# Kernel tuning notes

Hardware: AMD Instinct MI355X
Metric: run time of the kernel (lower is better)

## Reference

```python
import math
import jax, jax.numpy as jnp
from jax import lax
import numpy as np

D_MODEL = 2048
BATCH = 2
SEQ = 4096
DEPTH = 2

HEAD_DIM = 128
ROPE_THETA = 10000.0
Q_BLK = 128
NSA_HEADS = 8
NSA_KV_HEADS = 2
NSA_GROUP = NSA_HEADS // NSA_KV_HEADS
CMP_LEN = 32
CMP_STRIDE = 16
SEL_LEN = 64
SEL_TOPK = 16
WIN = 512
SEL_FORCE = 1.0e4
SB_HEADS = 8
DIFF_HEADS = 8
LAMBDA_STD = 0.1
N_EVEN = (DEPTH + 1) // 2
N_ODD = DEPTH // 2
DEEPNORM_ALPHA = (2.0 * DEPTH) ** 0.25
DEEPNORM_BETA = (8.0 * DEPTH) ** -0.25
LN_EPS = 1e-5
RMS_EPS = 1e-5
A_Q = NSA_HEADS * HEAD_DIM
A_KV = NSA_KV_HEADS * HEAD_DIM
A_GATES = 3 * NSA_HEADS
B_W = SB_HEADS * HEAD_DIM
EVEN_SIZES = (A_Q, A_KV, A_KV, A_KV, A_KV, A_KV, A_KV, A_GATES, A_Q, B_W, B_W, B_W, B_W)
EVEN_IN = A_Q + 6 * A_KV + A_GATES + A_Q + 4 * B_W
EVEN_OUT = A_Q + B_W
C_W = DIFF_HEADS * 2 * HEAD_DIM
ODD_SIZES = (C_W, C_W, C_W, C_W)
ODD_IN = 4 * C_W
ODD_OUT = C_W


def _split(h, sizes):
    offs = np.cumsum(np.array(sizes))[:-1].tolist()
    return jnp.split(h, offs, axis=-1)


def _rope_tables(seq):
    pos = jnp.arange(seq, dtype=jnp.float32)
    inv = ROPE_THETA ** (-jnp.arange(0, HEAD_DIM, 2, dtype=jnp.float32) / HEAD_DIM)
    ang = pos[:, None] * inv[None, :]
    return jnp.cos(ang), jnp.sin(ang)


def _rope(x, cos, sin):
    xf = x.astype(jnp.float32)
    x1, x2 = jnp.split(xf, 2, axis=-1)
    c = cos[None, :, None, :]
    s = sin[None, :, None, :]
    return jnp.concatenate([x1 * c - x2 * s, x2 * c + x1 * s], axis=-1).astype(x.dtype)


def _layer_norm(x, g, b):
    xf = x.astype(jnp.float32)
    mu = jnp.mean(xf, axis=-1, keepdims=True)
    var = jnp.mean(jnp.square(xf - mu), axis=-1, keepdims=True)
    y = (xf - mu) * lax.rsqrt(var + LN_EPS) * g.astype(jnp.float32) + b.astype(jnp.float32)
    return y.astype(x.dtype)


def _masked_softmax(s, mask):
    s = jnp.where(mask, s.astype(jnp.float32), -jnp.inf)
    m = jnp.max(s, axis=-1, keepdims=True)
    m = jnp.where(jnp.isfinite(m), m, 0.0)
    e = jnp.exp(s - m)
    den = jnp.sum(e, axis=-1, keepdims=True)
    return e / jnp.where(den > 0.0, den, 1.0)


def _nsa_compress(kv, pe, w1, w2):
    b, s, hk, d = kv.shape
    n_sub = CMP_LEN // CMP_STRIDE
    chunks = kv.reshape(b, s // CMP_STRIDE, CMP_STRIDE, hk, d)
    n_cmp = s // CMP_STRIDE - n_sub + 1
    blocks = jnp.concatenate([chunks[:, m:m + n_cmp] for m in range(n_sub)], axis=2)
    blocks = blocks + pe[None, None, :, None, :]
    flat = blocks.transpose(0, 1, 3, 2, 4).reshape(b, n_cmp, hk, CMP_LEN * d)
    return jax.nn.silu(flat @ w1) @ w2


def _nsa(q, kc, vc, ks, vs, kw, vw, gates, cos, sin, pe_k, pe_v, w1k, w2k, w1v, w2v):
    b, s = q.shape[0], q.shape[1]
    hk, g, d = NSA_KV_HEADS, NSA_GROUP, HEAD_DIM
    scale = HEAD_DIM ** -0.5
    t = jnp.arange(s)
    k_cmp = _nsa_compress(kc, pe_k, w1k, w2k)
    v_cmp = _nsa_compress(vc, pe_v, w1v, w2v)
    n_cmp = k_cmp.shape[1]
    qg = q.reshape(b, s, hk, g, d)
    sc = jnp.einsum('bthgd,bnhd->bhgtn', qg, k_cmp).astype(jnp.float32) * scale
    blk_end = jnp.arange(n_cmp) * CMP_STRIDE + CMP_LEN - 1
    p_cmp = _masked_softmax(sc, blk_end[None, :] <= t[:, None])
    o_cmp = jnp.einsum('bhgtn,bnhd->bthgd', p_cmp.astype(v_cmp.dtype), v_cmp)
    n_sel_blk = s // SEL_LEN
    c_start = jnp.arange(n_cmp) * CMP_STRIDE
    s_start = jnp.arange(n_sel_blk) * SEL_LEN
    overlap = ((c_start[:, None] < s_start[None, :] + SEL_LEN)
               & (c_start[:, None] + CMP_LEN > s_start[None, :])).astype(jnp.float32)
    imp = jnp.einsum('bhgtn,nj->bhtj', p_cmp, overlap)
    j_cur = t // SEL_LEN
    jj = jnp.arange(n_sel_blk)
    valid = jj[None, :] <= j_cur[:, None]
    forced = (jj[None, :] == 0) | (jj[None, :] == j_cur[:, None]) | (jj[None, :] == j_cur[:, None] - 1)
    score = jnp.where(forced, SEL_FORCE, jnp.where(valid, imp, -SEL_FORCE))
    n_sel = min(SEL_TOPK, n_sel_blk)
    _, idx = lax.top_k(score, n_sel)
    qr = _rope(q, cos, sin).reshape(b, s, hk, g, d).transpose(0, 2, 3, 1, 4)
    ks_b = _rope(ks, cos, sin).transpose(0, 2, 1, 3).reshape(b, hk, n_sel_blk, SEL_LEN, d)
    vs_b = vs.transpose(0, 2, 1, 3).reshape(b, hk, n_sel_blk, SEL_LEN, d)
    pad = ((0, 0), (0, 0), (WIN, 0), (0, 0))
    kw_p = jnp.pad(_rope(kw, cos, sin).transpose(0, 2, 1, 3), pad)
    vw_p = jnp.pad(vw.transpose(0, 2, 1, 3), pad)
    gather = jax.vmap(jax.vmap(lambda tab, ix: tab[ix]))

    def block(i):
        q0 = i * Q_BLK
        tq = q0 + jnp.arange(Q_BLK)
        qb = lax.dynamic_slice_in_dim(qr, q0, Q_BLK, axis=3)
        ib = lax.dynamic_slice_in_dim(idx, q0, Q_BLK, axis=2)
        kg = gather(ks_b, ib)
        vg = gather(vs_b, ib)
        s_sel = jnp.einsum('bhgqd,bhqnjd->bhgqnj', qb, kg).astype(jnp.float32) * scale
        pos = ib[..., None] * SEL_LEN + jnp.arange(SEL_LEN)
        m_sel = (pos <= tq[None, None, :, None, None]).reshape(b, hk, 1, Q_BLK, n_sel * SEL_LEN)
        p_sel = _masked_softmax(s_sel.reshape(b, hk, g, Q_BLK, n_sel * SEL_LEN), m_sel)
        p_sel = p_sel.reshape(b, hk, g, Q_BLK, n_sel, SEL_LEN).astype(vg.dtype)
        o_sel = jnp.einsum('bhgqnj,bhqnjd->bhgqd', p_sel, vg)
        kwb = lax.dynamic_slice_in_dim(kw_p, q0, WIN + Q_BLK, axis=2)
        vwb = lax.dynamic_slice_in_dim(vw_p, q0, WIN + Q_BLK, axis=2)
        spos = q0 - WIN + jnp.arange(WIN + Q_BLK)
        m_w = (spos[None, :] >= 0) & (spos[None, :] <= tq[:, None]) & (tq[:, None] - spos[None, :] < WIN)
        s_w = jnp.einsum('bhgqd,bhkd->bhgqk', qb, kwb).astype(jnp.float32) * scale
        p_w = _masked_softmax(s_w, m_w).astype(vwb.dtype)
        o_w = jnp.einsum('bhgqk,bhkd->bhgqd', p_w, vwb)
        return o_sel, o_w

    o_sel, o_win = lax.map(block, jnp.arange(s // Q_BLK))
    o_sel = o_sel.transpose(1, 0, 4, 2, 3, 5).reshape(b, s, hk, g, d)
    o_win = o_win.transpose(1, 0, 4, 2, 3, 5).reshape(b, s, hk, g, d)
    gt = jax.nn.sigmoid(gates.astype(jnp.float32)).reshape(b, s, hk, g, 3)
    o = gt[..., 0:1] * o_cmp + gt[..., 1:2] * o_sel + gt[..., 2:3] * o_win
    return o.reshape(b, s, hk * g * d).astype(q.dtype)


def _stick_breaking(q, k, v):
    b, s, h, d = q.shape
    scale = HEAD_DIM ** -0.5
    qh = q.transpose(0, 2, 1, 3)
    kh = k.transpose(0, 2, 1, 3)
    vh = v.transpose(0, 2, 1, 3)
    s_idx = jnp.arange(s)

    def block(i):
        q0 = i * Q_BLK
        tq = q0 + jnp.arange(Q_BLK)
        qb = lax.dynamic_slice_in_dim(qh, q0, Q_BLK, axis=2)
        z = jnp.einsum('bhqd,bhkd->bhqk', qb, kh).astype(jnp.float32) * scale
        mask = s_idx[None, :] < tq[:, None]
        log1m = jnp.where(mask, jax.nn.log_sigmoid(-z), 0.0)
        between = lax.cumsum(log1m, axis=3, reverse=True) - log1m
        a = jnp.where(mask, jnp.exp(jax.nn.log_sigmoid(z) + between), 0.0)
        return jnp.einsum('bhqk,bhkd->bhqd', a.astype(vh.dtype), vh)

    o = lax.map(block, jnp.arange(s // Q_BLK))
    return o.transpose(1, 0, 3, 2, 4).reshape(b, s, h * d)


def _diff_attn(q, k, v, lq1, lk1, lq2, lk2, gn_g, lambda_init, cos, sin):
    b, s = q.shape[0], q.shape[1]
    h, d = DIFF_HEADS, HEAD_DIM
    scale = HEAD_DIM ** -0.5
    qh = _rope(q.reshape(b, s, 2 * h, d), cos, sin).reshape(b, s, h, 2, d).transpose(0, 2, 3, 1, 4)
    kh = _rope(k.reshape(b, s, 2 * h, d), cos, sin).reshape(b, s, h, 2, d).transpose(0, 2, 3, 1, 4)
    vh = v.reshape(b, s, h, 2 * d).transpose(0, 2, 1, 3)
    lam = (jnp.exp(jnp.sum(lq1.astype(jnp.float32) * lk1.astype(jnp.float32)))
           - jnp.exp(jnp.sum(lq2.astype(jnp.float32) * lk2.astype(jnp.float32))) + lambda_init)
    s_idx = jnp.arange(s)

    def block(i):
        q0 = i * Q_BLK
        tq = q0 + jnp.arange(Q_BLK)
        qb = lax.dynamic_slice_in_dim(qh, q0, Q_BLK, axis=3)
        sc = jnp.einsum('bhcqd,bhckd->bhcqk', qb, kh).astype(jnp.float32) * scale
        p = _masked_softmax(sc, s_idx[None, :] <= tq[:, None])
        a = p[:, :, 0] - lam * p[:, :, 1]
        return jnp.einsum('bhqk,bhke->bhqe', a.astype(vh.dtype), vh)

    o = lax.map(block, jnp.arange(s // Q_BLK))
    o = o.transpose(1, 0, 3, 2, 4).reshape(b, s, h, 2 * d).astype(jnp.float32)
    o = o * lax.rsqrt(jnp.mean(jnp.square(o), axis=-1, keepdims=True) + RMS_EPS)
    o = o * gn_g.astype(jnp.float32).reshape(h, 2 * d) * (1.0 - lambda_init)
    return o.reshape(b, s, h * 2 * d).astype(q.dtype)


def _even_layer(x, w_in, pe_k, pe_v, w1k, w2k, w1v, w2v, w_out, ln_g, ln_b, cos, sin):
    b, s, _ = x.shape
    hproj = x @ w_in
    (qa, kc, vc, ks, vs, kw, vw, ga, gate_a, qb, kb, vb, gate_b) = _split(hproj, EVEN_SIZES)
    r = lambda t, hh: t.reshape(b, s, hh, HEAD_DIM)
    o_a = _nsa(r(qa, NSA_HEADS), r(kc, NSA_KV_HEADS), r(vc, NSA_KV_HEADS), r(ks, NSA_KV_HEADS),
               r(vs, NSA_KV_HEADS), r(kw, NSA_KV_HEADS), r(vw, NSA_KV_HEADS), ga, cos, sin,
               pe_k, pe_v, w1k, w2k, w1v, w2v) * jax.nn.silu(gate_a)
    o_b = _stick_breaking(r(qb, SB_HEADS), r(kb, SB_HEADS), r(vb, SB_HEADS)) * jax.nn.silu(gate_b)
    y = jnp.concatenate([o_a, o_b], axis=-1) @ w_out
    return _layer_norm(DEEPNORM_ALPHA * x + y, ln_g, ln_b)


def _odd_layer(x, w_in, lq1, lk1, lq2, lk2, gn_g, w_out, ln_g, ln_b, lambda_init, cos, sin):
    q, k, v, gate = _split(x @ w_in, ODD_SIZES)
    o = _diff_attn(q, k, v, lq1, lk1, lq2, lk2, gn_g, lambda_init, cos, sin) * jax.nn.silu(gate)
    return _layer_norm(DEEPNORM_ALPHA * x + o @ w_out, ln_g, ln_b)


def setup_inputs(seed: int = 0) -> dict:
    key = jax.random.key(seed)
    k = jax.random.split(key, 24)
    nrm = lambda kk, shape, sc: jax.random.normal(kk, shape, jnp.float32) * sc
    d = HEAD_DIM
    return {
        'x': nrm(k[0], (BATCH, SEQ, D_MODEL), 1.0),
        'ev_w_in': nrm(k[1], (N_EVEN, D_MODEL, EVEN_IN), D_MODEL ** -0.5),
# ... rest of the reference not shown
```

## Files before the change

kernel.hip:

```cpp
#include <hip/hip_runtime.h>
#include <hip/hip_cooperative_groups.h>
#include <cstdio>
#include <cstdint>
namespace cg = cooperative_groups;

#define LAS __attribute__((address_space(3)))
#define PG8_LAS LAS
#define DI __device__ __forceinline__
typedef unsigned short bf16_t;
typedef short bf16x8 __attribute__((ext_vector_type(8)));
typedef short s16x4 __attribute__((ext_vector_type(4)));
typedef float f32x2 __attribute__((ext_vector_type(2)));
typedef float f32x4 __attribute__((ext_vector_type(4)));
typedef float f32x16 __attribute__((ext_vector_type(16)));
typedef unsigned u32x2 __attribute__((ext_vector_type(2)));
typedef unsigned u32x4 __attribute__((ext_vector_type(4)));
typedef __bf16 bf16x2v __attribute__((ext_vector_type(2)));

DI int otid() { int t = threadIdx.x; asm volatile("" : "+v"(t)); return t; }
DI unsigned cvt2(float a, float b) { f32x2 v = {a, b}; bf16x2v r = __builtin_convertvector(v, bf16x2v); return __builtin_bit_cast(unsigned, r); }
DI float bf_lo(unsigned u) { return __uint_as_float(u << 16); }
DI float bf_hi(unsigned u) { return __uint_as_float(u & 0xffff0000u); }
DI float silu_f(float x) { return x / (1.0f + __expf(-x)); }
DI float sigmoid_f(float x) { return 1.0f / (1.0f + __expf(-x)); }
// ... 434 lines not shown
  } while (0)
DI void flash_pass(int tid, const bf16_t* Kg, int ldk, const bf16_t* Vg, int ldv, int tile0, int ntiles, LAS char* qs,
                   int klo, int khi, unsigned long long sel, f32x16 (&o)[4], float& m_run, float& l_run, LAS char* lds) {
  const int lane = tid & 63, r32 = lane & 31, hi = lane >> 5;
  const int first = tile0 * 64, last = (tile0 + ntiles - 1) * 64;
  Stage sA, sB;
  stage_load(tid, sA, Kg, ldk, Vg, ldv, first); stage_write(tid, sA, lds, 0);
  { const int k = first + 64; stage_load(tid, sA, Kg, ldk, Vg, ldv, k < last ? k : last); }
  { const int k = first + 128; stage_load(tid, sB, Kg, ldk, Vg, ldv, k < last ? k : last); }
  WBAR();
  for (int it = 0; it < ntiles; it += 2) {
    FP_COMPUTE(it, 0);
    stage_write(tid, sA, lds, 1);
    { const int k = first + (it + 3) * 64; stage_load(tid, sA, Kg, ldk, Vg, ldv, k < last ? k : last); }
    WBAR();
    if (it + 1 < ntiles) FP_COMPUTE(it + 1, 1);
    stage_write(tid, sB, lds, 0);
    { const int k = first + (it + 4) * 64; stage_load(tid, sB, Kg, ldk, Vg, ldv, k < last ? k : last); }
    WBAR();
  }
  __syncthreads();
}
constexpr int K2BUF = 8192, V2ROW = 576, V2BUF = 32 * V2ROW, LDS2_K0 = 0, LDS2_V0 = 2 * K2BUF;
struct Stage2 { bf16x8 k0, v0, v1; };
DI void stage2_load(int tid, Stage2& s, const bf16_t* __restrict__ Kg, int ldk, const bf16_t* __restrict__ Vg, int ldv, int key0) {
  s.k0 = *(const bf16x8*)(Kg + (size_t)(key0 + (tid >> 4)) * ldk + (tid & 15) * 8);
  const bf16_t* vp = Vg + (size_t)((tid >> 4) & 1) * SEQ * 128 + (tid & 15) * 8;
  s.v0 = *(const bf16x8*)(vp + (size_t)(key0 + (tid >> 5)) * ldv);
  s.v1 = *(const bf16x8*)(vp + (size_t)(key0 + 16 + (tid >> 5)) * ldv);
}
DI void stage2_write(int tid, const Stage2& s, LAS char* lds, int buf) {
  *(LAS bf16x8*)(lds + LDS2_K0 + buf * K2BUF + KSWZ(tid >> 4, (tid & 15) * 16)) = s.k0;
  *(LAS bf16x8*)(lds + LDS2_V0 + buf * V2BUF + (tid >> 5) * V2ROW + (tid & 31) * 16) = s.v0;
  *(LAS bf16x8*)(lds + LDS2_V0 + buf * V2BUF + (16 + (tid >> 5)) * V2ROW + (tid & 31) * 16) = s.v1;
}
#define F256_COMPUTE(IT, BUF) do { \
    const int hh = t - (IT) * 32; \
    f32x16 p0; for (int i = 0; i < 16; ++i) p0[i] = 0.f; \
    LAS char* Kb = lds + LDS2_K0 + (BUF) * K2BUF; \
    _Pragma("unroll") for (int d0 = 0; d0 < 8; ++d0) { const int cb = (d0 * 16 + hi * 8) * 2; const bf16x8 a0 = *(LAS bf16x8*)(Kb + KSWZ(r32, cb)); const bf16x8 qf = *(LAS bf16x8*)(qs + 1024 * d0); p0 = MFMA32(a0, qf, p0); } \
    if (!__all(hh >= 31)) { _Pragma("unroll") for (int r = 0; r < 16; ++r) p0[r] = crow(r, hi) <= hh ? p0[r] : NINF; } \
    float pm = p0[0]; \
    _Pragma("unroll") for (int r = 1; r < 16; ++r) pm = fmaxf(pm, p0[r]); \
    pm = pair_max(pm) * QK_C; \
    if (!__all(pm <= m_run + 8.0f)) { \
      const float mn = fmaxf(m_run, pm), alpha = __builtin_amdgcn_exp2f(m_run - mn); m_run = mn; l_run *= alpha; \
      _Pragma("unroll") for (int db = 0; db < 8; ++db) _Pragma("unroll") for (int r = 0; r < 16; ++r) o[db][r] *= alpha; } \
    const float nm = -m_run; float ls = 0.f; \
    _Pragma("unroll") for (int r = 0; r < 16; ++r) { p0[r] = __builtin_amdgcn_exp2f(fmaf(p0[r], QK_C, nm)); ls += p0[r]; } \
    l_run += ls; \
    bf16x8 pf[2]; pf[0] = pack8(p0, 0); pf[1] = pack8(p0, 8); \
    LAS char* vb = lds + LDS2_V0 + (BUF) * V2BUF + (4 * hi + q) * V2ROW + (16 * blk + 4 * pp) * 2; \
    _Pragma("unroll") for (int db = 0; db < 8; ++db) { \
      __builtin_amdgcn_sched_barrier(0); \
      _Pragma("unroll") for (int s2 = 0; s2 < 2; ++s2) { \
        const s16x4 lo = __builtin_amdgcn_ds_read_tr16_b64_v4i16((LAS s16x4*)(vb + (16 * s2) * V2ROW + 64 * db)); \
        const s16x4 h2 = __builtin_amdgcn_ds_read_tr16_b64_v4i16((LAS s16x4*)(vb + (16 * s2 + 8) * V2ROW + 64 * db)); \
        const bf16x8 vf = __builtin_shufflevector(lo, h2, 0, 1, 2, 3, 4, 5, 6, 7); \
        o[db] = MFMA32(vf, pf[s2], o[db]); } } \
    __builtin_amdgcn_sched_barrier(0); \
  } while (0)
DI void flash256_pass(int tid, const bf16_t* Kg, int ldk, const bf16_t* Vg, int ldv, int ntiles, LAS char* qs, int t, f32x16 (&o)[8], float& m_run, float& l_run, LAS char* lds) {
  const int lane = tid & 63, r32 = lane & 31, hi = lane >> 5;
  const int i16 = lane & 15, q = i16 >> 2, pp = i16 & 3, blk = (lane >> 4) & 1;
  const float NINF = -__builtin_inff();
  Stage2 sA, sB;
  const int last = (ntiles - 1) * 32;
  stage2_load(tid, sA, Kg, ldk, Vg, ldv, 0); stage2_write(tid, sA, lds, 0);
  stage2_load(tid, sA, Kg, ldk, Vg, ldv, 32);
  stage2_load(tid, sB, Kg, ldk, Vg, ldv, 64);
  WBAR();
  for (int it = 0; it < ntiles; it += 2) {
    F256_COMPUTE(it, 0);
    stage2_write(tid, sA, lds, 1);
    { const int k = (it + 3) * 32; stage2_load(tid, sA, Kg, ldk, Vg, ldv, k < last ? k : last); }
    WBAR();
    F256_COMPUTE(it + 1, 1);
    stage2_write(tid, sB, lds, 0);
    { const int k = (it + 4) * 32; stage2_load(tid, sB, Kg, ldk, Vg, ldv, k < last ? k : last); }
    WBAR();
  }
  __syncthreads();
}
#define LADD(ptr, v) __hip_atomic_fetch_add((ptr), (v), __ATOMIC_RELAXED, __HIP_MEMORY_SCOPE_WORKGROUP)
DI void cmp_importance(int tid, const bf16_t* Kg, int ntiles, LAS char* qs, int khi, float m_fin, float inv_l, int tl, LAS char* lds) {
  const int lane = tid & 63, r32 = lane & 31, hi = lane >> 5;
  LAS int* imp = (LAS int*)(lds + LDS_IMP) + tl * 65;
  const float NINF = -__builtin_inff();
  Stage st;
  stage_load(tid, st, Kg, 128, Kg, 128, 0); stage_write(tid, st, lds, 0); __syncthreads();
  for (int it = 0; it < ntiles; ++it) {
    const int key0 = it * 64, buf = it & 1;
    if (it + 1 < ntiles) stage_load(tid, st, Kg, 128, Kg, 128, key0 + 64);
    const int hh = khi - key0;
    if (__any(hh >= 0)) {
      f32x16 p0, p1; qkt(p0, p1, lds + LDS_K0 + buf * KBUF, qs, r32, hi);
#pragma unroll
      for (int r = 0; r < 16; ++r) { const int kk = crow(r, hi);
        p0[r] = kk <= hh ? __builtin_amdgcn_exp2f(fmaf(p0[r], QK_C, -m_fin)) * inv_l : 0.f;
        p1[r] = (kk + 32) <= hh ? __builtin_amdgcn_exp2f(fmaf(p1[r], QK_C, -m_fin)) * inv_l : 0.f; }
#pragma unroll
      for (int q = 0; q < 4; ++q) {
        const float a0 = (p0[4 * q] + p0[4 * q + 1]) + (p0[4 * q + 2] + p0[4 * q + 3]), a1 = (p1[4 * q] + p1[4 * q + 1]) + (p1[4 * q + 2] + p1[4 * q + 3]);
        const int g0 = 16 * it + 2 * q + hi, g1 = g0 + 8;
        LADD(imp + g0, (int)(a0 * 67108864.0f + 0.5f)); LADD(imp + g1, (int)(a1 * 67108864.0f + 0.5f));
        LADD(imp + g0 + 1, (int)(p0[4 * q + 3] * 67108864.0f + 0.5f));
        if (g1 + 1 < 64) LADD(imp + g1 + 1, (int)(p1[4 * q + 3] * 67108864.0f + 0.5f));
      }
    }
    if (it + 1 < ntiles) stage_write(tid, st, lds, buf ^ 1);
    __syncthreads();
  }
  (void)NINF;
}
DI void sb_pass(int tid, const bf16_t* Kg, int ldk, const bf16_t* Vg, int ldv, int tile_hi, LAS char* qs, int t, f32x16 (&o)[4], LAS char* lds) {
  const int lane = tid & 63, w = __builtin_amdgcn_readfirstlane(tid >> 6), r32 = lane & 31, hi = lane >> 5;
  LAS int* flags = (LAS int*)(lds + LDS_MISC);
  const float NINF = -__builtin_inff();
  float carry = 0.f;
  Stage st;
  stage_load(tid, st, Kg, ldk, Vg, ldv, tile_hi * 64); stage_write(tid, st, lds, 0); __syncthreads();
  for (int it = 0;; ++it) {
    const int tile = tile_hi - it, key0 = tile * 64, buf = it & 1;
    const bool more = tile > 0;
    if (more) stage_load(tid, st, Kg, ldk, Vg, ldv, key0 - 64);
    const int hh = t - 1 - key0;
    if (__any(hh >= 0)) {
      f32x16 p0, p1; qkt(p0, p1, lds + LDS_K0 + buf * KBUF, qs, r32, hi);
      float l0[16], l1[16];
#pragma unroll
      for (int r = 0; r < 16; ++r) { const int kk = crow(r, hi);
        { const float Z = p0[r] * QK_C; const float sp = fmaxf(Z, 0.f) + __builtin_amdgcn_logf(1.0f + __builtin_amdgcn_exp2f(-fabsf(Z))); const bool v = kk <= hh; l0[r] = v ? -sp : 0.f; p0[r] = v ? Z - sp : NINF; }
        { const float Z = p1[r] * QK_C; const float sp = fmaxf(Z, 0.f) + __builtin_amdgcn_logf(1.0f + __builtin_amdgcn_exp2f(-fabsf(Z))); const bool v = (kk + 32) <= hh; l1[r] = v ? -sp : 0.f; p1[r] = v ? Z - sp : NINF; } }
      float run = 0.f;
#pragma unroll
      for (int q = 3; q >= 0; --q) { const float A = (l1[4 * q] + l1[4 * q + 1]) + (l1[4 * q + 2] + l1[4 * q + 3]); const float Ap = __shfl_xor(A, 32, 64);
        const float T = carry + run + (hi == 0 ? Ap : 0.f);
        const float e2 = l1[4 * q + 3], e1 = e2 + l1[4 * q + 2], e0 = e1 + l1[4 * q + 1];
        p1[4 * q + 3] = __builtin_amdgcn_exp2f(p1[4 * q + 3] + T); p1[4 * q + 2] = __builtin_amdgcn_exp2f(p1[4 * q + 2] + T + e2);
        p1[4 * q + 1] = __builtin_amdgcn_exp2f(p1[4 * q + 1] + T + e1); p1[4 * q] = __builtin_amdgcn_exp2f(p1[4 * q] + T + e0);
        run += A + Ap; }
#pragma unroll
      for (int q = 3; q >= 0; --q) { const float A = (l0[4 * q] + l0[4 * q + 1]) + (l0[4 * q + 2] + l0[4 * q + 3]); const float Ap = __shfl_xor(A, 32, 64);
        const float T = carry + run + (hi == 0 ? Ap : 0.f);
        const float e2 = l0[4 * q + 3], e1 = e2 + l0[4 * q + 2], e0 = e1 + l0[4 * q + 1];
        p0[4 * q + 3] = __builtin_amdgcn_exp2f(p0[4 * q + 3] + T); p0[4 * q + 2] = __builtin_amdgcn_exp2f(p0[4 * q + 2] + T + e2);
        p0[4 * q + 1] = __builtin_amdgcn_exp2f(p0[4 * q + 1] + T + e1); p0[4 * q] = __builtin_amdgcn_exp2f(p0[4 * q] + T + e0);
        run += A + Ap; }
      carry += run;
      pv(o, lds + LDS_V0 + buf * VBUF, p0, p1, lane);
    }
    const int wdone = __all(carry < -150.0f) ? 1 : 0;
    if (lane == 0) flags[(it & 1) * 8 + w] = wdone;
    if (more) stage_write(tid, st, lds, buf ^ 1);
    __syncthreads();
    int alld = 1;
#pragma unroll
    for (int i = 0; i < 8; ++i) alld &= flags[(it & 1) * 8 + i];
    if (!more || alld) break;
  }
  __syncthreads();
}

DI int next_item(int* counter, LAS char* lds) {
  LAS int* slot = (LAS int*)(lds + LDS_MISC + 128);
  if (threadIdx.x == 0) *slot = atomicAdd(counter, 1);
// ... 7 lines not shown
}
#define ST_NEXT(ptr) do { (ptr) += 2048; asm volatile("" : "+v"(ptr)); } while (0)
DI void stash_set(float* st, const f32x16 (&o)[4], float sc) {
#pragma unroll
  for (int db = 0; db < 4; ++db)
#pragma unroll
    for (int q4 = 0; q4 < 4; ++q4) { f32x4 v = {o[db][4 * q4] * sc, o[db][4 * q4 + 1] * sc, o[db][4 * q4 + 2] * sc, o[db][4 * q4 + 3] * sc}; *(f32x4*)st = v; ST_NEXT(st); }
}
DI void stash_add(float* st, const f32x16 (&o)[4], float sc) {
#pragma unroll
  for (int db = 0; db < 4; ++db)
#pragma unroll
    for (int q4 = 0; q4 < 4; ++q4) { f32x4 v = *(const f32x4*)st; v[0] += o[db][4 * q4] * sc; v[1] += o[db][4 * q4 + 1] * sc; v[2] += o[db][4 * q4 + 2] * sc; v[3] += o[db][4 * q4 + 3] * sc; *(f32x4*)st = v; ST_NEXT(st); }
}
DI void nsa_item(const Params& p, int item, LAS char* lds, float* stash) {
  const int tid = otid(), w = __builtin_amdgcn_readfirstlane(tid >> 6), lane = tid & 63, r32 = lane & 31, hi = lane >> 5;
  const int jc = 63 - (item >> 2), b = (item >> 1) & 1, hk = item & 1, g = w & 3, qh = w >> 2;
  const int t0 = jc * 64, tl = 32 * qh + r32, t = t0 + tl, head = hk * 4 + g; const size_t row = (size_t)b * SEQ + t;
  const bf16_t* H0 = (const bf16_t*)(p.ws + OFF_E);
  const bf16_t* Qraw = (const bf16_t*)(p.ws + OFF_QRAW);
  const bf16_t* Kc = (const bf16_t*)(p.ws + OFF_KCMP) + (size_t)(b * 2 + hk) * 256 * 128; const bf16_t* Vc = (const bf16_t*)(p.ws + OFF_VCMP) + (size_t)(b * 2 + hk) * 256 * 128;
  bf16_t* Ocat = (bf16_t*)(p.ws + OFF_A);
  float* st = stash + (size_t)blockIdx.x * 32768 + tid * 4;
  const bf16_t* gap = HBLK(H0, NB0, b, 60) + (size_t)t * 128 + head * 3;
  const float g0 = sigmoid_f(bf_lo((unsigned)gap[0])), g1 = sigmoid_f(bf_lo((unsigned)gap[1])), g2 = sigmoid_f(bf_lo((unsigned)gap[2]));
  LAS int* imp = (LAS int*)(lds + LDS_IMP); LAS unsigned* msk = (LAS unsigned*)(lds + LDS_MASK);
  for (int i = tid; i < 64 * 65; i += 512) imp[i] = 0;
  if (tid < 128) msk[tid] = 0u;
  LAS char* qs = lds + LDS_Q + w * 8192 + lane * 16; f32x16 o[4]; float m_run, l_run;
  load_q(qs, Qraw + row * 1024 + head * 128 + 8 * hi);
  const int nmax = t >= 31 ? (t - 31) >> 4 : -1;
  const int ncm = (((t0 + 63 - 31) >> 4) >> 6) + 1;
  zero_o(o); m_run = -1e30f; l_run = 0.f;
  flash_pass(tid, Kc, 128, Vc, 128, 0, ncm, qs, 0, nmax, ~0ull, o, m_run, l_run, lds);
  { const float lt = pair_sum(l_run), inv = lt > 0.f ? 1.0f / lt : 0.f; stash_set(st, o, inv * g0);
    if (jc >= 16) cmp_importance(tid, Kc, ncm, qs, nmax, m_run, inv, tl, lds); }
  unsigned long long sel = ~0ull;
  if (jc >= 16) {
    __syncthreads();
#pragma unroll 1
    for (int qi = 0; qi < 8; ++qi) { const int q = 8 * w + qi, j = lane;
      const bool forced = j == 0 || j == jc || j == jc - 1; const int sc = forced ? 0x7fffffff : (j <= jc ? imp[q * 65 + j] : -1);
      int rank = 0;
#pragma unroll
      for (int j2 = 0; j2 < 64; ++j2) { const int s2 = __builtin_amdgcn_readlane(sc, j2); rank += (s2 > sc || (s2 == sc && j2 < j)) ? 1 : 0; }
      const unsigned long long m = __ballot(rank < 16 && j <= jc);
      if (lane == 0) { msk[2 * q] = (unsigned)m; msk[2 * q + 1] = (unsigned)(m >> 32); } }
    __syncthreads();
    sel = (unsigned long long)msk[2 * tl] | ((unsigned long long)msk[2 * tl + 1] << 32);
  }
  load_q(qs, HBLK(H0, NB0, b, head) + (size_t)t * 128 + 8 * hi);
  zero_o(o); m_run = -1e30f; l_run = 0.f;
  flash_pass(tid, HBLK(H0, NB0, b, 12 + hk), 128, HBLK(H0, NB0, b, 14 + hk), 128, 0, jc + 1, qs, 0, t, sel, o, m_run, l_run, lds);
  { const float lt = pair_sum(l_run), inv = lt > 0.f ? 1.0f / lt : 0.f; stash_add(st, o, inv * g1); }
  const int wt0 = jc >= 8 ? jc - 8 : 0;
  zero_o(o); m_run = -1e30f; l_run = 0.f;
  flash_pass(tid, HBLK(H0, NB0, b, 16 + hk), 128, HBLK(H0, NB0, b, 18 + hk), 128, wt0, jc - wt0 + 1, qs, t - 511, t, ~0ull, o, m_run, l_run, lds);
  { const float lt = pair_sum(l_run), inv = (lt > 0.f ? 1.0f / lt : 0.f) * g2;
    const bf16_t* gate = HBLK(H0, NB0, b, 20 + head) + (size_t)t * 128; bf16_t* dst = Ocat + row * DM + head * 128; const float* stp = st;
#pragma unroll
    for (int db = 0; db < 4; ++db)
#pragma unroll
      for (int q4 = 0; q4 < 4; ++q4) { const int d = 32 * db + 8 * q4 + 4 * hi; const u32x2 gv = *(const u32x2*)(gate + d); float v[4];
        const f32x4 sv = *(const f32x4*)stp; ST_NEXT(stp);
#pragma unroll
        for (int i = 0; i < 4; ++i) v[i] = sv[i] + o[db][4 * q4 + i] * inv;
        u32x2 ov; ov.x = cvt2(v[0] * silu_f(bf_lo(gv.x)), v[1] * silu_f(bf_hi(gv.x))); ov.y = cvt2(v[2] * silu_f(bf_lo(gv.y)), v[3] * silu_f(bf_hi(gv.y)));
        *(u32x2*)(dst + d) = ov; } }
}
DI void sb_item(const Params& p, int idx, LAS char* lds) {
  const int tid = otid(), w = __builtin_amdgcn_readfirstlane(tid >> 6), lane = tid & 63, r32 = lane & 31, hi = lane >> 5;
  const int qb = 15 - (idx >> 4), b = (idx >> 3) & 1, h = idx & 7, t = 256 * qb + 32 * w + r32; const size_t row = (size_t)b * SEQ + t;
  const bf16_t* H0 = (const bf16_t*)(p.ws + OFF_E); bf16_t* Ocat = (bf16_t*)(p.ws + OFF_A);
  LAS char* qs = lds + LDS_Q + w * 8192 + lane * 16; f32x16 o[4]; load_q(qs, HBLK(H0, NB0, b, 28 + h) + (size_t)t * 128 + 8 * hi); zero_o(o);
  sb_pass(tid, HBLK(H0, NB0, b, 36 + h), 128, HBLK(H0, NB0, b, 44 + h), 128, 4 * qb + 3, qs, t, o, lds);
  const bf16_t* gate = HBLK(H0, NB0, b, 52 + h) + (size_t)t * 128; bf16_t* dst = Ocat + row * DM + 1024 + h * 128;
#pragma unroll
  for (int db = 0; db < 4; ++db)
#pragma unroll
    for (int q4 = 0; q4 < 4; ++q4) { const int d = 32 * db + 8 * q4 + 4 * hi; const u32x2 gv = *(const u32x2*)(gate + d);
      u32x2 ov; ov.x = cvt2(o[db][4 * q4] * silu_f(bf_lo(gv.x)), o[db][4 * q4 + 1] * silu_f(bf_hi(gv.x))); ov.y = cvt2(o[db][4 * q4 + 2] * silu_f(bf_lo(gv.y)), o[db][4 * q4 + 3] * silu_f(bf_hi(gv.y)));
      *(u32x2*)(dst + d) = ov; }
}
DI void diff_item(const Params& p, int item, LAS char* lds) {
  const int tid = otid(), w = __builtin_amdgcn_readfirstlane(tid >> 6), lane = tid & 63, r32 = lane & 31, hi = lane >> 5;
  const int qb = 15 - (item >> 5), b = (item >> 4) & 1, h = (item >> 1) & 7, c = item & 1, t = 256 * qb + 32 * w + r32; const size_t row = (size_t)b * SEQ + t;
  const bf16_t* H1 = (const bf16_t*)(p.ws + OFF_E);
  bf16_t* Oc = (bf16_t*)(p.ws + (c ? OFF_B : OFF_A));
  LAS char* qs = lds + LDS_Q + w * 8192 + lane * 16; f32x16 o[8]; float m_run = -1e30f, l_run = 0.f;
#pragma unroll
  for (int db = 0; db < 8; ++db)
#pragma unroll
    for (int r = 0; r < 16; ++r) o[db][r] = 0.f;
  load_q(qs, HBLK(H1, NB1, b, 2 * h + c) + (size_t)t * 128 + 8 * hi);
  flash256_pass(tid, HBLK(H1, NB1, b, 16 + 2 * h + c), 128, HBLK(H1, NB1, b, 32 + 2 * h), 128, 8 * qb + 8, qs, t, o, m_run, l_run, lds);
  const float lt = pair_sum(l_run), inv = lt > 0.f ? 1.0f / lt : 0.f;
  bf16_t* dst = Oc + row * DM + h * 256;
#pragma unroll
  for (int db = 0; db < 8; ++db)
#pragma unroll
    for (int q4 = 0; q4 < 4; ++q4) { const int d = 32 * db + 8 * q4 + 4 * hi;
      u32x2 ov; ov.x = cvt2(o[db][4 * q4] * inv, o[db][4 * q4 + 1] * inv); ov.y = cvt2(o[db][4 * q4 + 2] * inv, o[db][4 * q4 + 3] * inv); *(u32x2*)(dst + d) = ov; }
}

#define XB_TMO      128
#define XB_XCNT(j)  (256  + 64 * (j))
#define XB_XSUB(j)  (1280 + 64 * (j))
#define XB_XGEN(j)  (2304 + 64 * (j))
#define XB_TOP      3328
#define XB_TOPGEN   3392
#define XCD_BAR_WORDS 3456
#define XB_SPIN_CAP (1u << 18)
DI unsigned xb_ld(unsigned* p)              { return __hip_atomic_load(p, __ATOMIC_RELAXED, __HIP_MEMORY_SCOPE_AGENT); }
DI unsigned xb_add(unsigned* p, unsigned v) { return __hip_atomic_fetch_add(p, v, __ATOMIC_RELAXED, __HIP_MEMORY_SCOPE_AGENT); }
DI unsigned xb_xcc_id() { return (unsigned)__builtin_amdgcn_s_getreg((3 << 11) | 20) & 0xFu; }
#define XB_SPIN(cond, bar) do { unsigned _sp = 0; while (cond) { __builtin_amdgcn_s_sleep(1); \
    if ((++_sp & 255u) == 0u) { if (xb_ld(&(bar)[XB_TMO])) break; if (_sp > XB_SPIN_CAP) { atomicAdd(&(bar)[XB_TMO], 1u); break; } } } } while (0)
struct XcdBarrier { unsigned* bar; unsigned x; volatile LAS unsigned* st; };
DI XcdBarrier xcd_barrier_post(unsigned* bar, volatile LAS unsigned* st) {
    XcdBarrier b; b.bar = bar; b.x = xb_xcc_id(); b.st = st;
    if (threadIdx.x == 0) (void)xb_add(&bar[XB_XCNT(b.x)], 1u);
    return b;
}
DI void xcd_barrier_complete(unsigned* bar, unsigned x, unsigned& nloc, unsigned& nx) {
    const unsigned G = gridDim.x * gridDim.y * gridDim.z;
    unsigned sum, cntx, mine, sp = 0u;
    for (;;) {
        sum = 0u; cntx = 0u; mine = 0u;
#pragma unroll
        for (unsigned j = 0; j < 16; ++j) { const unsigned c = xb_ld(&bar[XB_XCNT(j)]); sum += c; cntx += (c > 0u) ? 1u : 0u; mine = (j == x) ? c : mine; }
        if (sum == G) break;
        __builtin_amdgcn_s_sleep(1);
        if ((++sp & 255u) == 0u) { if (xb_ld(&bar[XB_TMO])) break; if (sp > XB_SPIN_CAP) { atomicAdd(&bar[XB_TMO], 1u); break; } }
    }
    nloc = mine > 0u ? mine : 1u; nx = cntx > 0u ? cntx : 1u;
}
DI void xcd_barrier(const XcdBarrier& b) {
    asm volatile("s_waitcnt vmcnt(0)" ::: "memory");
    __syncthreads();
    if (threadIdx.x == 0) {
        unsigned* bar = b.bar;
        __builtin_amdgcn_s_waitcnt(0);
        unsigned nloc = b.st[0], nx = b.st[1];
        if (nloc == 0u) { xcd_barrier_complete(bar, b.x, nloc, nx); b.st[0] = nloc; b.st[1] = nx; }
        const unsigned old = xb_add(&bar[XB_XSUB(b.x)], 1u);
        const unsigned gen = old / nloc;
        if (old + 1u == (gen + 1u) * nloc) {
            __builtin_amdgcn_fence(__ATOMIC_RELEASE, "agent");
            asm volatile("s_waitcnt vmcnt(0)" ::: "memory");
            const unsigned og = xb_add(&bar[XB_TOP], 1u);
            const unsigned tg = og / nx;
            if (og + 1u == (tg + 1u) * nx) xb_add(&bar[XB_TOPGEN], 1u);
            else XB_SPIN(xb_ld(&bar[XB_TOPGEN]) == tg, bar);
            __builtin_amdgcn_fence(__ATOMIC_ACQUIRE, "agent");
            xb_add(&bar[XB_XGEN(b.x)], 1u);
            asm volatile("s_waitcnt vmcnt(0)" ::: "memory");
        } else {
            XB_SPIN(xb_ld(&bar[XB_XGEN(b.x)]) == gen, bar);
            __builtin_amdgcn_fence(__ATOMIC_ACQUIRE, "agent");
            asm volatile("s_waitcnt vmcnt(0)" ::: "memory");
        }
    }
    __syncthreads();
}

__global__ void __launch_bounds__(512) mega(Params p) {
  extern __shared__ __attribute__((aligned(16))) unsigned char shm[];
  LAS char* lds = (LAS char*)shm;
  cg::grid_group grid = cg::this_grid();
  const int bid = blockIdx.x, nb = gridDim.x;
  char* ws = p.ws;
  if (ws == nullptr) grid.sync();
  volatile LAS unsigned* xst = (volatile LAS unsigned*)(lds + LDS_XB);
  if (threadIdx.x == 0) { xst[0] = 0u; xst[1] = 0u; }
  __syncthreads();
  const XcdBarrier xbar = xcd_barrier_post((unsigned*)(ws + OFF_BAR), xst);
#define Xb ((bf16_t*)(ws + OFF_A))
#define cosT ((float*)(ws + OFF_COS))
#define sinT ((float*)(ws + OFF_SIN))
#define cnt ((int*)(ws + OFF_CNT))
#define lamp ((float*)(ws + OFF_CNT + 64))
#define PHASE_IDS int tid = threadIdx.x; asm volatile("" : "+v"(tid)); const size_t gtid = (size_t)bid * 512 + tid, gsz = (size_t)nb * 512; (void)gtid; (void)gsz;

  for (int rep0 = 0; rep0 < REP_P0; ++rep0) { PHASE_IDS
    for (size_t i = gtid; i < (size_t)NTOK * DM / 8; i += gsz) { const f32x4 a = ((const f32x4*)p.x)[2 * i], c = ((const f32x4*)p.x)[2 * i + 1];
      u32x4 w; w.x = cvt2(a[0], a[1]); w.y = cvt2(a[2], a[3]); w.z = cvt2(c[0], c[1]); w.w = cvt2(c[2], c[3]); ((u32x4*)Xb)[i] = w; }
    for (size_t i = gtid; i < (size_t)SEQ * 64; i += gsz) { const int t = (int)(i >> 6), f = (int)(i & 63);
      const float inv = (float)exp2(-(double)f * (13.287712379549449 / 64.0));
      const float ang = (float)t * inv; double rev = (double)ang * 0.15915494309189535; rev -= floor(rev); const float rf = (float)rev;
      cosT[i] = __builtin_amdgcn_cosf(rf); sinT[i] = __builtin_amdgcn_sinf(rf); }
    if (gtid == 0) { for (int i = 0; i < 8; ++i) cnt[i] = 0; float s1 = 0.f, s2 = 0.f; for (int i = 0; i < 128; ++i) { s1 += p.od_lq1[i] * p.od_lk1[i]; s2 += p.od_lq2[i] * p.od_lk2[i]; }
      lamp[0] = __expf(s1) - __expf(s2) + LAMBDA_INIT; }
    int base = 0; LAS float* tl = (LAS float*)lds;
    tr_matrix(p.ev_w_in, EV_IN, DM, N0, 1, (bf16_t*)(ws + OFF_B), base, bid, nb, tl);
    tr_matrix(p.ev_w1_k, 128, 4096, 128, 0, (bf16_t*)(ws + OFF_W1KT), base, bid, nb, tl);
    tr_matrix(p.ev_w1_v, 128, 4096, 128, 0, (bf16_t*)(ws + OFF_W1VT), base, bid, nb, tl);
    tr_matrix(p.ev_w2_k, 128, 128, 128, 3, (bf16_t*)(ws + OFF_W2KT), base, bid, nb, tl);
    tr_matrix(p.ev_w2_v, 128, 128, 128, 0, (bf16_t*)(ws + OFF_W2VT), base, bid, nb, tl);
  }
  xcd_barrier(xbar);
  { pg8::Gemm g{Xb, (const bf16_t*)(ws + OFF_B), NTOK, N0, DM}; pg8::StaticOrder S; S.init(NTOK, N0, nb, bid);
    pg8::EpiH E{(bf16_t*)(ws + OFF_E), NB0, (bf16_t*)(ws + OFF_QRAW), 1024, cosT, sinT, (1u << 6) | (1u << 8), 4, 4};
    for (int rep = 0; rep < REP_GEMM; ++rep) pg8::gemm_phase<pg8::EpiH, pg8::StaticOrder>((LAS unsigned char*)shm, g, S, E);
  }
  xcd_barrier(xbar);
  for (int rep2 = 0; rep2 < REP_P2; ++rep2)
  if (bid < 64) compress_block(p, bid, lds);
  xcd_barrier(xbar);
  for (int rep = 0; rep < REP_P3; ++rep) { if (rep) xcd_barrier(xbar);
  for (;;) { const int item = next_item(cnt + 2 * rep, lds); if (item >= 512 + 192) break;
    if (item >= 512) {
      LAS float* tl = (LAS float*)lds;
      for (int u = 0; u < 8; ++u) { const int ti = (item - 512) * 8 + u;
        if (ti < 1024) transpose_tile(p.od_w_in, N1, DM, 2, (bf16_t*)(ws + OFF_B), (ti >> 4) * 128, (ti & 15) * 128, tl);
        else if (ti < 1280) transpose_tile(p.od_w_out, DM, DM, 0, (bf16_t*)(ws + OFF_BTO1), ((ti - 1024) >> 4) * 128, ((ti - 1024) & 15) * 128, tl);
        else transpose_tile(p.ev_w_out, DM, DM, 0, (bf16_t*)(ws + OFF_BTO0), ((ti - 1280) >> 4) * 128, ((ti - 1280) & 15) * 128, tl); }
      continue; }
#ifndef SKIP_NSA
    if (item < 256) nsa_item(p, item, lds, p.out);
#endif
#ifndef SKIP_SB
    if (item >= 256) sb_item(p, item - 256, lds);
#endif
  } }
  xcd_barrier(xbar);
  { pg8::Gemm g{(const bf16_t*)(ws + OFF_A), (const bf16_t*)(ws + OFF_BTO0), NTOK, DM, DM}; pg8::StaticOrder S; S.init(NTOK, DM, nb, bid);
    pg8::EpiRes E{p.out, p.x, DM};
    for (int rep = 0; rep < REP_GEMM; ++rep) pg8::gemm_phase<pg8::EpiRes, pg8::StaticOrder>((LAS unsigned char*)shm, g, S, E);
  }
  xcd_barrier(xbar);
  for (int r = 0; r < REP_LN; ++r) ln_phase(p.out, p.ev_ln_g, p.ev_ln_b, nullptr, (bf16_t*)(ws + OFF_A), (float*)(ws + OFF_SSQ));
  for (int r = 0; r < REP_SYNC; ++r) xcd_barrier(xbar);
  xcd_barrier(xbar);
  { pg8::Gemm g{(const bf16_t*)(ws + OFF_A), (const bf16_t*)(ws + OFF_B), NTOK, N1, DM}; pg8::StaticOrder S; S.init(NTOK, N1, nb, bid);
    pg8::EpiH E{(bf16_t*)(ws + OFF_E), NB1, nullptr, 0, cosT, sinT, 0u, 16, 0};
    for (int rep = 0; rep < REP_GEMM; ++rep) pg8::gemm_phase<pg8::EpiH, pg8::StaticOrder>((LAS unsigned char*)shm, g, S, E);
  }
  xcd_barrier(xbar);
  {
    for (int rep = 0; rep < REP_P7; ++rep) { if (rep) xcd_barrier(xbar);
    for (;;) { const int item = next_item(cnt + 1 + 2 * rep, lds); if (item >= 512) break;
#ifndef SKIP_DIFF
      diff_item(p, item, lds);
#endif
    } } }
  xcd_barrier(xbar);
  { const int tid = otid(), w = tid >> 6, lane = tid & 63;
    const float lam = lamp[0];
    bf16_t* O0 = (bf16_t*)(ws + OFF_A); const bf16_t* O1 = (const bf16_t*)(ws + OFF_B); const bf16_t* H1 = (const bf16_t*)(ws + OFF_E);
    for (int pr = bid * 8 + w; pr < NTOK * 8; pr += nb * 8) { const size_t row = (size_t)(pr >> 3); const int h = pr & 7, c0 = h * 256 + 4 * lane;
      const u32x2 a = *(const u32x2*)(O0 + row * DM + c0), bq = *(const u32x2*)(O1 + row * DM + c0), gv = *(const u32x2*)(HBLK(H1, NB1, (int)(row >> 12), 48 + 2 * h + (lane >> 5)) + (size_t)(row & 4095) * 128 + ((4 * lane) & 127));
      const f32x4 gn = *(const f32x4*)(p.od_gn_g + c0);
      float u[4] = {bf_lo(a.x) - lam * bf_lo(bq.x), bf_hi(a.x) - lam * bf_hi(bq.x), bf_lo(a.y) - lam * bf_lo(bq.y), bf_hi(a.y) - lam * bf_hi(bq.y)};
      const float ss = wave_sum((u[0] * u[0] + u[1] * u[1]) + (u[2] * u[2] + u[3] * u[3]));
      const float r = __builtin_amdgcn_rsqf(ss * (1.0f / 256.0f) + 1e-5f) * (1.0f - LAMBDA_INIT);
      u32x2 ov; ov.x = cvt2(u[0] * r * gn[0] * silu_f(bf_lo(gv.x)), u[1] * r * gn[1] * silu_f(bf_hi(gv.x))); ov.y = cvt2(u[2] * r * gn[2] * silu_f(bf_lo(gv.y)), u[3] * r * gn[3] * silu_f(bf_hi(gv.y)));
      *(u32x2*)(O0 + row * DM + c0) = ov; } }
  xcd_barrier(xbar);
  { pg8::Gemm g{(const bf16_t*)(ws + OFF_A), (const bf16_t*)(ws + OFF_BTO1), NTOK, DM, DM}; pg8::StaticOrder S; S.init(NTOK, DM, nb, bid);
    pg8::EpiRes1 E{(float*)(ws + OFF_E), p.out, (const float*)(ws + OFF_SSQ), p.ev_ln_g, p.ev_ln_b, DM};
    for (int rep = 0; rep < REP_GEMM; ++rep) pg8::gemm_phase<pg8::EpiRes1, pg8::StaticOrder>((LAS unsigned char*)shm, g, S, E);
  }
  xcd_barrier(xbar);
  for (int r = 0; r < REP_LN; ++r) ln_phase((const float*)(ws + OFF_E), p.od_ln_g, p.od_ln_b, p.out, nullptr, nullptr);
}

extern "C" void kernel_launch(void* const* d_in, const int* in_sizes, int n_in, void* d_out, int out_size, void* d_ws, size_t ws_size, hipStream_t stream) {
  constexpr size_t kDynLds = 156672 + 16;
  static int grid_blocks = 0;
  if (!grid_blocks) {
    int dev = 0, cus = 0, per_cu = 0;
    (void)hipGetDevice(&dev);
    (void)hipDeviceGetAttribute(&cus, hipDeviceAttributeMultiprocessorCount, dev);
    (void)hipFuncSetAttribute((const void*)mega, hipFuncAttributeMaxDynamicSharedMemorySize, (int)kDynLds);
    (void)hipOccupancyMaxActiveBlocksPerMultiprocessor(&per_cu, mega, 512, kDynLds);
    if (per_cu < 1) fprintf(stderr, "occupancy query says 0 blocks per CU\n");
    if (ws_size < WS_NEED) fprintf(stderr, "workspace too small: %zu < %zu\n", ws_size, WS_NEED);
    grid_blocks = cus < 256 ? cus : 256;
  }
  Params p{};
  const float* const* in = (const float* const*)d_in;
  p.x = in[0]; p.ev_w_in = in[1]; p.ev_pe_k = in[2]; p.ev_pe_v = in[3]; p.ev_w1_k = in[4]; p.ev_w2_k = in[5]; p.ev_w1_v = in[6]; p.ev_w2_v = in[7];
  p.ev_w_out = in[8]; p.ev_ln_g = in[9]; p.ev_ln_b = in[10]; p.od_w_in = in[11]; p.od_lq1 = in[12]; p.od_lk1 = in[13]; p.od_lq2 = in[14]; p.od_lk2 = in[15];
  p.od_gn_g = in[16]; p.od_w_out = in[17]; p.od_ln_g = in[18]; p.od_ln_b = in[19]; p.out = (float*)d_out; p.ws = (char*)d_ws;
  (void)hipMemsetAsync((char*)d_ws + OFF_CNT, 0, 256 + XCD_BAR_WORDS * 4, stream);
  void* args[] = {&p};
  hipError_t e = hipLaunchCooperativeKernel((void*)mega, dim3(grid_blocks), dim3(512), args, kDynLds, stream);
  if (e != hipSuccess) fprintf(stderr, "cooperative launch failed: %s (grid %d)\n", hipGetErrorString(e), grid_blocks);
}
```

Baseline: 1.272 ms.

## Fuse differential attention pair and group-norm gate epilogue into one work item

Each differential-attention work item now covers a 128-query block with both attention components: the two halves of the workgroup process component 0 and 1, sharing a single staged V tile and loading both K tiles in a new flash pass. The component-1 output is scaled by lambda and handed through LDS to the component-0 waves, which subtract it, apply the RMS group norm, gain and SiLU gate, and write the final result directly. This removes the separate elementwise combine phase, one grid-wide barrier, and the round trip of both component outputs through global memory. In exchange it adds an extra block-wide sync per item and halves the query rows per item, which changes load balance and the ratio of K/V loading to compute.

```diff
diff --git a/kernel.hip b/kernel.hip
--- a/kernel.hip
+++ b/kernel.hip
@@ -540,6 +540,68 @@
   }
   __syncthreads();
 }
+#define F256C_COMPUTE(IT, BUF) do { \
+    const int hh = t - (IT) * 32; \
+    f32x16 p0; for (int i = 0; i < 16; ++i) p0[i] = 0.f; \
+    LAS char* Kb = lds + ((BUF) * 2 + grp) * K2BUF; \
+    _Pragma("unroll") for (int d0 = 0; d0 < 8; ++d0) { const int cb = (d0 * 16 + hi * 8) * 2; const bf16x8 a0 = *(LAS bf16x8*)(Kb + KSWZ(r32, cb)); const bf16x8 qf = *(LAS bf16x8*)(qs + 1024 * d0); p0 = MFMA32(a0, qf, p0); } \
+    if (!__all(hh >= 31)) { _Pragma("unroll") for (int r = 0; r < 16; ++r) p0[r] = crow(r, hi) <= hh ? p0[r] : NINF; } \
+    float pm = p0[0]; \
+    _Pragma("unroll") for (int r = 1; r < 16; ++r) pm = fmaxf(pm, p0[r]); \
+    pm = pair_max(pm) * QK_C; \
+    if (!__all(pm <= m_run + 8.0f)) { \
+      const float mn = fmaxf(m_run, pm), alpha = __builtin_amdgcn_exp2f(m_run - mn); m_run = mn; l_run *= alpha; \
+      _Pragma("unroll") for (int db = 0; db < 8; ++db) _Pragma("unroll") for (int r = 0; r < 16; ++r) o[db][r] *= alpha; } \
+    const float nm = -m_run; float ls = 0.f; \
+    _Pragma("unroll") for (int r = 0; r < 16; ++r) { p0[r] = __builtin_amdgcn_exp2f(fmaf(p0[r], QK_C, nm)); ls += p0[r]; } \
+    l_run += ls; \
+    bf16x8 pf[2]; pf[0] = pack8(p0, 0); pf[1] = pack8(p0, 8); \
+    LAS char* vb = lds + LDS3_V0 + (BUF) * V2BUF + (4 * hi + q) * V2ROW + (16 * blk + 4 * pp) * 2; \
+    _Pragma("unroll") for (int db = 0; db < 8; ++db) { \
+      __builtin_amdgcn_sched_barrier(0); \
+      _Pragma("unroll") for (int s2 = 0; s2 < 2; ++s2) { \
+        const s16x4 lo = __builtin_amdgcn_ds_read_tr16_b64_v4i16((LAS s16x4*)(vb + (16 * s2) * V2ROW + 64 * db)); \
+        const s16x4 h2 = __builtin_amdgcn_ds_read_tr16_b64_v4i16((LAS s16x4*)(vb + (16 * s2 + 8) * V2ROW + 64 * db)); \
+        const bf16x8 vf = __builtin_shufflevector(lo, h2, 0, 1, 2, 3, 4, 5, 6, 7); \
+        o[db] = MFMA32(vf, pf[s2], o[db]); } } \
+    __builtin_amdgcn_sched_barrier(0); \
+  } while (0)
+constexpr int LDS3_V0 = 4 * K2BUF;
+struct Stage3 { bf16x8 k0, k1, v0, v1; };
+DI void stage3_load(int tid, Stage3& s, const bf16_t* __restrict__ K0g, const bf16_t* __restrict__ K1g, const bf16_t* __restrict__ Vg, int key0) {
+  const size_t ko = (size_t)(key0 + (tid >> 4)) * 128 + (tid & 15) * 8;
+  s.k0 = *(const bf16x8*)(K0g + ko); s.k1 = *(const bf16x8*)(K1g + ko);
+  const bf16_t* vp = Vg + (size_t)((tid >> 4) & 1) * SEQ * 128 + (tid & 15) * 8;
+  s.v0 = *(const bf16x8*)(vp + (size_t)(key0 + (tid >> 5)) * 128); s.v1 = *(const bf16x8*)(vp + (size_t)(key0 + 16 + (tid >> 5)) * 128);
+}
+DI void stage3_write(int tid, const Stage3& s, LAS char* lds, int buf) {
+  *(LAS bf16x8*)(lds + (buf * 2 + 0) * K2BUF + KSWZ(tid >> 4, (tid & 15) * 16)) = s.k0;
+  *(LAS bf16x8*)(lds + (buf * 2 + 1) * K2BUF + KSWZ(tid >> 4, (tid & 15) * 16)) = s.k1;
+  *(LAS bf16x8*)(lds + LDS3_V0 + buf * V2BUF + (tid >> 5) * V2ROW + (tid & 31) * 16) = s.v0;
+  *(LAS bf16x8*)(lds + LDS3_V0 + buf * V2BUF + (16 + (tid >> 5)) * V2ROW + (tid & 31) * 16) = s.v1;
+}
+DI void flash256c_pass(int tid, const bf16_t* K0g, const bf16_t* K1g, const bf16_t* Vg, int ntiles, LAS char* qs, int t, f32x16 (&o)[8], float& m_run, float& l_run, LAS char* lds) {
+  const int lane = tid & 63, r32 = lane & 31, hi = lane >> 5;
+  const int i16 = lane & 15, q = i16 >> 2, pp = i16 & 3, blk = (lane >> 4) & 1;
+  const int grp = __builtin_amdgcn_readfirstlane(tid >> 8);
+  const float NINF = -__builtin_inff();
+  Stage3 st;
+  const int last = (ntiles - 1) * 32;
+  stage3_load(tid, st, K0g, K1g, Vg, 0); stage3_write(tid, st, lds, 0);
+  stage3_load(tid, st, K0g, K1g, Vg, 32);
+  WBAR();
+  for (int it = 0; it < ntiles; it += 2) {
+    F256C_COMPUTE(it, 0);
+    stage3_write(tid, st, lds, 1);
+    { const int k = (it + 2) * 32; stage3_load(tid, st, K0g, K1g, Vg, k < last ? k : last); }
+    WBAR();
+    F256C_COMPUTE(it + 1, 1);
+    stage3_write(tid, st, lds, 0);
+    { const int k = (it + 3) * 32; stage3_load(tid, st, K0g, K1g, Vg, k < last ? k : last); }
+    WBAR();
+  }
+  __syncthreads();
+}
 #define LADD(ptr, v) __hip_atomic_fetch_add((ptr), (v), __ATOMIC_RELAXED, __HIP_MEMORY_SCOPE_WORKGROUP)
 DI void cmp_importance(int tid, const bf16_t* Kg, int ntiles, LAS char* qs, int khi, float m_fin, float inv_l, int tl, LAS char* lds) {
   const int lane = tid & 63, r32 = lane & 31, hi = lane >> 5;
@@ -713,25 +775,46 @@
       u32x2 ov; ov.x = cvt2(o[db][4 * q4] * silu_f(bf_lo(gv.x)), o[db][4 * q4 + 1] * silu_f(bf_hi(gv.x))); ov.y = cvt2(o[db][4 * q4 + 2] * silu_f(bf_lo(gv.y)), o[db][4 * q4 + 3] * silu_f(bf_hi(gv.y)));
       *(u32x2*)(dst + d) = ov; }
 }
-DI void diff_item(const Params& p, int item, LAS char* lds) {
+DI void diff_item(const Params& p, int item, LAS char* lds, float lam) {
   const int tid = otid(), w = __builtin_amdgcn_readfirstlane(tid >> 6), lane = tid & 63, r32 = lane & 31, hi = lane >> 5;
-  const int qb = 15 - (item >> 5), b = (item >> 4) & 1, h = (item >> 1) & 7, c = item & 1, t = 256 * qb + 32 * w + r32; const size_t row = (size_t)b * SEQ + t;
+  const int qb = 31 - (item >> 4), b = (item >> 3) & 1, h = item & 7, c = w >> 2, t = 128 * qb + 32 * (w & 3) + r32; const size_t row = (size_t)b * SEQ + t;
   const bf16_t* H1 = (const bf16_t*)(p.ws + OFF_E);
-  bf16_t* Oc = (bf16_t*)(p.ws + (c ? OFF_B : OFF_A));
   LAS char* qs = lds + LDS_Q + w * 8192 + lane * 16; f32x16 o[8]; float m_run = -1e30f, l_run = 0.f;
 #pragma unroll
   for (int db = 0; db < 8; ++db)
 #pragma unroll
     for (int r = 0; r < 16; ++r) o[db][r] = 0.f;
   load_q(qs, HBLK(H1, NB1, b, 2 * h + c) + (size_t)t * 128 + 8 * hi);
-  flash256_pass(tid, HBLK(H1, NB1, b, 16 + 2 * h + c), 128, HBLK(H1, NB1, b, 32 + 2 * h), 128, 8 * qb + 8, qs, t, o, m_run, l_run, lds);
+  flash256c_pass(tid, HBLK(H1, NB1, b, 16 + 2 * h), HBLK(H1, NB1, b, 17 + 2 * h), HBLK(H1, NB1, b, 32 + 2 * h), 4 * qb + 4, qs, t, o, m_run, l_run, lds);
   const float lt = pair_sum(l_run), inv = lt > 0.f ? 1.0f / lt : 0.f;
-  bf16_t* dst = Oc + row * DM + h * 256;
-#pragma unroll
-  for (int db = 0; db < 8; ++db)
-#pragma unroll
-    for (int q4 = 0; q4 < 4; ++q4) { const int d = 32 * db + 8 * q4 + 4 * hi;
-      u32x2 ov; ov.x = cvt2(o[db][4 * q4] * inv, o[db][4 * q4 + 1] * inv); ov.y = cvt2(o[db][4 * q4 + 2] * inv, o[db][4 * q4 + 3] * inv); *(u32x2*)(dst + d) = ov; }
+  LAS char* X = lds + (tid & 255) * 8;
+  if (c == 1) {
+    const float sc = inv * lam;
+#pragma unroll
+    for (int db = 0; db < 8; ++db)
+#pragma unroll
+      for (int q4 = 0; q4 < 4; ++q4) { u32x2 ov; ov.x = cvt2(o[db][4 * q4] * sc, o[db][4 * q4 + 1] * sc); ov.y = cvt2(o[db][4 * q4 + 2] * sc, o[db][4 * q4 + 3] * sc); *(LAS u32x2*)(X + (db * 4 + q4) * 2048) = ov; }
+  }
+  __syncthreads();
+  if (c == 0) {
+    float sq = 0.f;
+#pragma unroll
+    for (int db = 0; db < 8; ++db)
+#pragma unroll
+      for (int q4 = 0; q4 < 4; ++q4) { const u32x2 x1 = *(LAS u32x2*)(X + (db * 4 + q4) * 2048);
+        o[db][4 * q4] = o[db][4 * q4] * inv - bf_lo(x1.x); o[db][4 * q4 + 1] = o[db][4 * q4 + 1] * inv - bf_hi(x1.x); o[db][4 * q4 + 2] = o[db][4 * q4 + 2] * inv - bf_lo(x1.y); o[db][4 * q4 + 3] = o[db][4 * q4 + 3] * inv - bf_hi(x1.y);
+        sq += (o[db][4 * q4] * o[db][4 * q4] + o[db][4 * q4 + 1] * o[db][4 * q4 + 1]) + (o[db][4 * q4 + 2] * o[db][4 * q4 + 2] + o[db][4 * q4 + 3] * o[db][4 * q4 + 3]); }
+    const float r = __builtin_amdgcn_rsqf(pair_sum(sq) * (1.0f / 256.0f) + 1e-5f) * (1.0f - LAMBDA_INIT);
+    bf16_t* dst = (bf16_t*)(p.ws + OFF_A) + row * DM + h * 256;
+#pragma unroll
+    for (int db = 0; db < 8; ++db)
+#pragma unroll
+      for (int q4 = 0; q4 < 4; ++q4) { const int d = 32 * db + 8 * q4 + 4 * hi;
+        const u32x2 gv = *(const u32x2*)(HBLK(H1, NB1, b, 48 + 2 * h + (db >> 2)) + (size_t)t * 128 + (d & 127)); const f32x4 gn = *(const f32x4*)(p.od_gn_g + h * 256 + d);
+        u32x2 ov; ov.x = cvt2(o[db][4 * q4] * r * gn[0] * silu_f(bf_lo(gv.x)), o[db][4 * q4 + 1] * r * gn[1] * silu_f(bf_hi(gv.x)));
+        ov.y = cvt2(o[db][4 * q4 + 2] * r * gn[2] * silu_f(bf_lo(gv.y)), o[db][4 * q4 + 3] * r * gn[3] * silu_f(bf_hi(gv.y))); *(u32x2*)(dst + d) = ov; }
+  }
+  __syncthreads();
 }
 
 #define XB_TMO      128
@@ -868,25 +951,8 @@
     for (int rep = 0; rep < REP_GEMM; ++rep) pg8::gemm_phase<pg8::EpiH, pg8::StaticOrder>((LAS unsigned char*)shm, g, S, E);
   }
   xcd_barrier(xbar);
-  {
-    for (int rep = 0; rep < REP_P7; ++rep) { if (rep) xcd_barrier(xbar);
-    for (;;) { const int item = next_item(cnt + 1 + 2 * rep, lds); if (item >= 512) break;
-#ifndef SKIP_DIFF
-      diff_item(p, item, lds);
-#endif
-    } } }
-  xcd_barrier(xbar);
-  { const int tid = otid(), w = tid >> 6, lane = tid & 63;
-    const float lam = lamp[0];
-    bf16_t* O0 = (bf16_t*)(ws + OFF_A); const bf16_t* O1 = (const bf16_t*)(ws + OFF_B); const bf16_t* H1 = (const bf16_t*)(ws + OFF_E);
-    for (int pr = bid * 8 + w; pr < NTOK * 8; pr += nb * 8) { const size_t row = (size_t)(pr >> 3); const int h = pr & 7, c0 = h * 256 + 4 * lane;
-      const u32x2 a = *(const u32x2*)(O0 + row * DM + c0), bq = *(const u32x2*)(O1 + row * DM + c0), gv = *(const u32x2*)(HBLK(H1, NB1, (int)(row >> 12), 48 + 2 * h + (lane >> 5)) + (size_t)(row & 4095) * 128 + ((4 * lane) & 127));
-      const f32x4 gn = *(const f32x4*)(p.od_gn_g + c0);
-      float u[4] = {bf_lo(a.x) - lam * bf_lo(bq.x), bf_hi(a.x) - lam * bf_hi(bq.x), bf_lo(a.y) - lam * bf_lo(bq.y), bf_hi(a.y) - lam * bf_hi(bq.y)};
-      const float ss = wave_sum((u[0] * u[0] + u[1] * u[1]) + (u[2] * u[2] + u[3] * u[3]));
-      const float r = __builtin_amdgcn_rsqf(ss * (1.0f / 256.0f) + 1e-5f) * (1.0f - LAMBDA_INIT);
-      u32x2 ov; ov.x = cvt2(u[0] * r * gn[0] * silu_f(bf_lo(gv.x)), u[1] * r * gn[1] * silu_f(bf_hi(gv.x))); ov.y = cvt2(u[2] * r * gn[2] * silu_f(bf_lo(gv.y)), u[3] * r * gn[3] * silu_f(bf_hi(gv.y)));
-      *(u32x2*)(O0 + row * DM + c0) = ov; } }
+  { const float lam = __uint_as_float(__builtin_amdgcn_readfirstlane(__float_as_uint(lamp[0])));
+    for (;;) { const int item = next_item(cnt + 1, lds); if (item >= 512) break; diff_item(p, item, lds, lam); } }
   xcd_barrier(xbar);
   { pg8::Gemm g{(const bf16_t*)(ws + OFF_A), (const bf16_t*)(ws + OFF_BTO1), NTOK, DM, DM}; pg8::StaticOrder S; S.init(NTOK, DM, nb, bid);
     pg8::EpiRes1 E{(float*)(ws + OFF_E), p.out, (const float*)(ws + OFF_SSQ), p.ev_ln_g, p.ev_ln_b, DM};
```

New measurement: 1.255 ms. About the same (-1.3%).
